# Kernel optimization log

Measured on AMD Instinct MI355X. Metric: run time of the kernel, lower is better.

## Reference

```python
import math
import jax, jax.numpy as jnp
from jax import lax

D_MODEL = 1024
BATCH = 1
SEQ = 16384
DEPTH = 2
DEC_BATCH = 32
DEC_SEQ = 4
PAST_LEN = 16384

HEAD_DIM = 64
D_ATT = D_MODEL // 2
N_ATT_HEADS = D_ATT // HEAD_DIM
D_RNN = D_MODEL - D_ATT
N_RNN_BLOCKS = 8
RNN_BLOCK = D_RNN // N_RNN_BLOCKS
CONV_WIDTH = 4
LRU_C = 8.0
DILATED_PATTERNS = ((128, 1), (512, 4), (2048, 16))
MAX_WINDOW = max(w for w, _ in DILATED_PATTERNS)
BAND = DILATED_PATTERNS[0][0] // DILATED_PATTERNS[0][1]
ROPE_THETA = 500000.0
ROT_DIM = HEAD_DIM // 4
D_FF = -(-8 * D_MODEL // (3 * 256)) * 256
D_IN = 3 * D_ATT + 2 * D_RNN
RMS_EPS = 1e-6


F32 = jnp.float32


def _rmsnorm(x, g):
    x32 = x.astype(F32)
    y = x32 * lax.rsqrt(jnp.mean(x32 * x32, axis=-1, keepdims=True) + RMS_EPS)
    return (y * g.astype(F32)).astype(x.dtype)


def _rope_partial(x, pos):
    half = ROT_DIM // 2
    inv = ROPE_THETA ** (-jnp.arange(half, dtype=F32) * 2.0 / ROT_DIM)
    ang = pos.astype(F32)[:, None] * inv[None, :]
    cos = jnp.cos(ang)[None, :, None, :]
    sin = jnp.sin(ang)[None, :, None, :]
    xr = x[..., :ROT_DIM].astype(F32)
    x1, x2 = xr[..., :half], xr[..., half:]
    rot = jnp.concatenate([x1 * cos - x2 * sin, x2 * cos + x1 * sin], axis=-1)
    return jnp.concatenate([rot.astype(x.dtype), x[..., ROT_DIM:]], axis=-1)


def _masked_softmax(s, valid):
    s = jnp.where(valid, s, -jnp.inf)
    m = jnp.max(s, axis=-1, keepdims=True)
    e = jnp.exp(s - m)
    den = jnp.sum(e, axis=-1, keepdims=True)
    return e / den, m[..., 0] + jnp.log(den[..., 0])


def _dilated_band_prompt(q, k, v, dil):
    B, S, H, E = q.shape
    span = dil * BAND
    Sp = -(-S // span) * span
    nb = Sp // span

    def blocks(t):
        t = jnp.pad(t, ((0, 0), (0, Sp - S), (0, 0), (0, 0)))
        return t.reshape(B, nb, BAND, dil, H, E)

    def with_prev(t):
        prev = jnp.pad(t, ((0, 0), (1, 0), (0, 0), (0, 0), (0, 0), (0, 0)))[:, :-1]
        return jnp.concatenate([prev, t], axis=2)

    qb = blocks(q)
    kk, vv = with_prev(blocks(k)), with_prev(blocks(v))
    s = jnp.einsum('bjarhe,bjcrhe->bjrhac', qb, kk) * (1.0 / math.sqrt(E))
    a = jnp.arange(BAND)[:, None]
    c = jnp.arange(2 * BAND)[None, :]
    dist = BAND + a - c
    band_ok = (dist >= 0) & (dist <= BAND)
    j = jnp.arange(nb)[:, None, None]
    valid = band_ok[None] & ((j > 0) | (c >= BAND)[None])
    p, lse = _masked_softmax(s, valid[None, :, None, None])
    o = jnp.einsum('bjrhac,bjcrhe->bjarhe', p, vv).reshape(B, Sp, H, E)[:, :S]
    lse = lse.transpose(0, 1, 4, 2, 3).reshape(B, Sp, H)[:, :S]
    return o, lse


def _dilated_gather_sample(q, kcat, vcat, dil, w_buf):
    B, T, H, E = q.shape
    i = jnp.arange(T)[:, None]
    mm = jnp.arange(BAND + 1)[None, :]
    idx = w_buf + i - dil * mm
    valid = idx >= 0
    idx = jnp.maximum(idx, 0)
    kg = kcat[:, idx]
    vg = vcat[:, idx]
    s = jnp.einsum('bthe,btmhe->bhtm', q, kg) * (1.0 / math.sqrt(E))
    p, lse = _masked_softmax(s, valid[None, None])
    o = jnp.einsum('bhtm,btmhe->bthe', p, vg)
    return o, lse.transpose(0, 2, 1)


def _merge_by_denominator(outs, lses):
    w = jax.nn.softmax(jnp.stack(lses, axis=0), axis=0)
    return jnp.sum(w[..., None] * jnp.stack(outs, axis=0), axis=0)


def _rglru(xc, h0, w_ga, b_ga, w_gx, b_gx, lam):
    B, T, _ = xc.shape
    x32 = xc.astype(F32)
    xb = x32.reshape(B, T, N_RNN_BLOCKS, RNN_BLOCK)
    r = jax.nn.sigmoid(jnp.einsum('btnc,ncd->btnd', xb, w_ga.astype(F32)).reshape(B, T, D_RNN) + b_ga.astype(F32))
    ig = jax.nn.sigmoid(jnp.einsum('btnc,ncd->btnd', xb, w_gx.astype(F32)).reshape(B, T, D_RNN) + b_gx.astype(F32))
    log_a = -LRU_C * r * jax.nn.softplus(-lam.astype(F32))
    a = jnp.exp(log_a)
    b = jnp.sqrt(-jnp.expm1(2.0 * log_a)) * (ig * x32)

    def step(h, ab):
        at, bt = ab
        h = at * h + bt
        return h, h

    h_last, hs = lax.scan(step, h0.astype(F32), (a.swapaxes(0, 1), b.swapaxes(0, 1)))
    return hs.swapaxes(0, 1), h_last


def _layer(x, pos, cache_k, cache_v, conv_state, h0,
           g1, w_in, conv_w, conv_b, w_ga, b_ga, w_gx, b_gx, lam, w_out,
           g2, w_fg, w_fu, w_fd, prompt):
    B, T, _ = x.shape
    hn = _rmsnorm(x, g1)
    z = hn @ w_in
    q, k, v, xr, yg = jnp.split(z, [D_ATT, 2 * D_ATT, 3 * D_ATT, 3 * D_ATT + D_RNN], axis=-1)
    q = _rope_partial(q.reshape(B, T, N_ATT_HEADS, HEAD_DIM), pos)
    k = _rope_partial(k.reshape(B, T, N_ATT_HEADS, HEAD_DIM), pos)
    v = v.reshape(B, T, N_ATT_HEADS, HEAD_DIM)
    q32 = q.astype(F32)
    if prompt:
        res = [_dilated_band_prompt(q32, k.astype(F32), v.astype(F32), d) for _, d in DILATED_PATTERNS]
        keep = min(MAX_WINDOW, T)
        new_k, new_v = k[:, T - keep:], v[:, T - keep:]
    else:
        w_buf = cache_k.shape[1]
        kcat = jnp.concatenate([cache_k, k], axis=1)
        vcat = jnp.concatenate([cache_v, v], axis=1)
        res = [_dilated_gather_sample(q32, kcat.astype(F32), vcat.astype(F32), d, w_buf) for _, d in DILATED_PATTERNS]
        new_k, new_v = kcat[:, T:], vcat[:, T:]
    att = _merge_by_denominator([o for o, _ in res], [l for _, l in res])
    att = att.astype(x.dtype).reshape(B, T, D_ATT)
    xpad = jnp.concatenate([conv_state, xr], axis=1)
    xc = sum(xpad[:, j:j + T] * conv_w[j] for j in range(CONV_WIDTH)) + conv_b
    new_conv = xpad[:, T:]
    hs, h_last = _rglru(xc, h0, w_ga, b_ga, w_gx, b_gx, lam)
    rnn = hs.astype(x.dtype) * jax.nn.gelu(yg, approximate=True)
    x = x + jnp.concatenate([att, rnn], axis=-1) @ w_out
    hf = _rmsnorm(x, g2)
    x = x + (jax.nn.silu(hf @ w_fg) * (hf @ w_fu)) @ w_fd
    return x, new_k, new_v, new_conv, h_last.astype(x.dtype)


def setup_inputs(seed: int = 0) -> dict:
    key = jax.random.key(seed)
    ks = jax.random.split(key, 24)
    w_buf = min(MAX_WINDOW, PAST_LEN)
    nrm = lambda k, shape, s: jax.random.normal(k, shape, F32) * s
    a0 = jax.random.uniform(ks[14], (DEPTH, D_RNN), F32, minval=0.9, maxval=0.999)
    sa = a0 ** (1.0 / LRU_C)
    return {
        "x_prompt": nrm(ks[0], (BATCH, SEQ, D_MODEL), 1.0),
        "x_sample": nrm(ks[1], (DEC_BATCH, DEC_SEQ, D_MODEL), 1.0),
        "cache_k": nrm(ks[2], (DEPTH, DEC_BATCH, w_buf, N_ATT_HEADS, HEAD_DIM), 1.0),
        "cache_v": nrm(ks[3], (DEPTH, DEC_BATCH, w_buf, N_ATT_HEADS, HEAD_DIM), 1.0),
        "state_conv": nrm(ks[4], (DEPTH, DEC_BATCH, CONV_WIDTH - 1, D_RNN), 1.0),
        "state_h": nrm(ks[5], (DEPTH, DEC_BATCH, D_RNN), 0.5),
        "norm1_g": 1.0 + nrm(ks[6], (DEPTH, D_MODEL), 0.01),
        "w_in": nrm(ks[7], (DEPTH, D_MODEL, D_IN), D_MODEL ** -0.5),
        "conv_w": nrm(ks[8], (DEPTH, CONV_WIDTH, D_RNN), CONV_WIDTH ** -0.5),
        "conv_b": nrm(ks[9], (DEPTH, D_RNN), 0.01),
        "w_gate_a": nrm(ks[10], (DEPTH, N_RNN_BLOCKS, RNN_BLOCK, RNN_BLOCK), RNN_BLOCK ** -0.5),
        "b_gate_a": nrm(ks[11], (DEPTH, D_RNN), 0.01),
        "w_gate_x": nrm(ks[12], (DEPTH, N_RNN_BLOCKS, RNN_BLOCK, RNN_BLOCK), RNN_BLOCK ** -0.5),
        "b_gate_x": nrm(ks[13], (DEPTH, D_RNN), 0.01),
        "lru_lambda": jnp.log(sa) - jnp.log1p(-sa),
        "w_out": nrm(ks[15], (DEPTH, D_MODEL, D_MODEL), D_MODEL ** -0.5),
        "norm2_g": 1.0 + nrm(ks[16], (DEPTH, D_MODEL), 0.01),
        "w_ffn_gate": nrm(ks[17], (DEPTH, D_MODEL, D_FF), D_MODEL ** -0.5),
        "w_ffn_up": nrm(ks[18], (DEPTH, D_MODEL, D_FF), D_MODEL ** -0.5),
        "w_ffn_down": nrm(ks[19], (DEPTH, D_FF, D_MODEL), D_FF ** -0.5),
        "final_norm_g": 1.0 + nrm(ks[20], (D_MODEL,), 0.01),
    }


def reference(x_prompt, x_sample, cache_k, cache_v, state_conv, state_h,
              norm1_g, w_in, conv_w, conv_b, w_gate_a, b_gate_a, w_gate_x, b_gate_x,
              lru_lambda, w_out, norm2_g, w_ffn_gate, w_ffn_up, w_ffn_down, final_norm_g):
    B, S, _ = x_prompt.shape
    T = x_sample.shape[1]
    pos_p = jnp.arange(S, dtype=jnp.int32)
    pos_s = PAST_LEN + jnp.arange(T, dtype=jnp.int32)
    xp, xs = x_prompt, x_sample
    pk, pv, pc, ph, sk, sv, sc, sh = [], [], [], [], [], [], [], []
    for l in range(DEPTH):
        w = (norm1_g[l], w_in[l], conv_w[l], conv_b[l], w_gate_a[l], b_gate_a[l],
             w_gate_x[l], b_gate_x[l], lru_lambda[l], w_out[l], norm2_g[l],
             w_ffn_gate[l], w_ffn_up[l], w_ffn_down[l])
        conv0 = jnp.zeros((B, CONV_WIDTH - 1, D_RNN), xp.dtype)
        h0 = jnp.zeros((B, D_RNN), xp.dtype)
        xp, k1, v1, c1, h1 = _layer(xp, pos_p, None, None, conv0, h0, *w, prompt=True)
        xs, k2, v2, c2, h2 = _layer(xs, pos_s, cache_k[l], cache_v[l], state_conv[l], state_h[l], *w, prompt=False)
        pk.append(k1); pv.append(v1); pc.append(c1); ph.append(h1)
        sk.append(k2); sv.append(v2); sc.append(c2); sh.append(h2)
    y_prompt = _rmsnorm(xp, final_norm_g)
    y_sample = _rmsnorm(xs, final_norm_g)
    return (y_prompt, y_sample,
            jnp.stack(pk), jnp.stack(pv), jnp.stack(pc), jnp.stack(ph),
            jnp.stack(sk), jnp.stack(sv), jnp.stack(sc), jnp.stack(sh))
```

## Files before the change

### kernel.hip

```cpp
#define MK_ONE_LAUNCH 1
#include <hip/hip_runtime.h>
#include <cstdio>
#include <cstdint>

namespace pg8 {
#define PG8_LAS __attribute__((address_space(3)))
typedef unsigned short bf16_t;
typedef short bf16x8 __attribute__((ext_vector_type(8)));
typedef float f32x4 __attribute__((ext_vector_type(4)));
typedef unsigned u32x4 __attribute__((ext_vector_type(4)));
constexpr int BM = 256, BK = 64, HALF = 128, HTB = HALF * BK * 2  , STAGE_BYTES = 8 * HTB, NXCD = 8, WGM = 8;

__host__ __device__ __forceinline__ int lds_byte(int r, int c) { const int st = (r >> 4) * 2 + (c >> 5), rr = r & 15, cc = c & 31, ob = rr * 64 + cc * 2; return st * 1024 + (ob ^ (((ob >> 9) & 1) << 5)); }
__host__ __device__ __forceinline__ void stage_rc(int b, int& R, int& C) { const int st = b / 1024, sb = b % 1024, swz = sb ^ (((sb >> 9) & 1) << 5); R = (st >> 1) * 16 + swz / 64; C = (st & 1) * 32 + (swz % 64) / 2; }
__host__ __device__ __forceinline__ int perm32(int rho) { const int n = rho >> 4, i = rho & 15; return 8 * (i >> 2) + 4 * n + (i & 3); }

struct Unit { int pm, pn; };
struct Gemm { const bf16_t* A; const bf16_t* Bt; int M, N, K; };

struct StaticOrder {
    int nM, nN, nwg, G, c;
    __host__ __device__ void init(int M, int N, int G_, int c_) { nM = M / BM; nN = N / BM; nwg = nM * nN; G = G_; c = c_; }
    __host__ __device__ bool next(int i, Unit& u) const {
        const long L = (long)i * G + c; if (L >= nwg) return false;
// ... 351 lines not shown
#pragma unroll
                    for (int e = 0; e < 4; ++e) { const float g = acc[ai][0][m][n][e] * rs, up = acc[ai][1][m][n][e] * rs; hv[4 * n + e] = g * up * sigmoidf_(g); }
                u32x4 w; w.x = cvtpk(hv[0], hv[1]); w.y = cvtpk(hv[2], hv[3]); w.z = cvtpk(hv[4], hv[5]); w.w = cvtpk(hv[6], hv[7]);
                *(u32x4*)(H + (size_t)row * DFF + c0) = w;
                asm volatile("" ::: "memory");
            }
        }
    }
};

#define XB_TMO      128
#define XB_XCNT(j)  (256  + 64 * (j))
#define XB_XSUB(j)  (1280 + 64 * (j))
#define XB_XGEN(j)  (2304 + 64 * (j))
#define XB_TOP      3328
#define XB_TOPGEN   3392
#define XCD_BAR_WORDS 3456
#define XB_SPIN_CAP (1u << 18)
__device__ __forceinline__ unsigned xb_ld(unsigned* p)              { return __hip_atomic_load(p, __ATOMIC_RELAXED, __HIP_MEMORY_SCOPE_AGENT); }
__device__ __forceinline__ unsigned xb_add(unsigned* p, unsigned v) { return __hip_atomic_fetch_add(p, v, __ATOMIC_RELAXED, __HIP_MEMORY_SCOPE_AGENT); }
__device__ __forceinline__ unsigned xb_xcc_id() { return (unsigned)__builtin_amdgcn_s_getreg((3 << 11) | 20) & 0xFu; }
#define XB_SPIN(cond, bar) do { unsigned _sp = 0; while (cond) { __builtin_amdgcn_s_sleep(1); \
    if ((++_sp & 255u) == 0u) { if (xb_ld(&(bar)[XB_TMO])) break; if (_sp > XB_SPIN_CAP) { atomicAdd(&(bar)[XB_TMO], 1u); break; } } } } while (0)
struct XcdBarrier { unsigned* bar; unsigned x; volatile LAS unsigned* st; };
__device__ __forceinline__ XcdBarrier xcd_barrier_post(unsigned* bar, volatile LAS unsigned* st) {
    XcdBarrier b; b.bar = bar; b.x = xb_xcc_id(); b.st = st;
    if (threadIdx.x == 0) (void)xb_add(&bar[XB_XCNT(b.x)], 1u);
    return b;
}
__device__ __forceinline__ void xcd_barrier_complete(unsigned* bar, unsigned x, unsigned& nloc, unsigned& nx) {
    const unsigned G = gridDim.x * gridDim.y * gridDim.z;
    unsigned sum, cnt, mine, sp = 0u;
    for (;;) {
        sum = 0u; cnt = 0u; mine = 0u;
#pragma unroll
        for (unsigned j = 0; j < 16; ++j) { const unsigned c = xb_ld(&bar[XB_XCNT(j)]); sum += c; cnt += (c > 0u) ? 1u : 0u; mine = (j == x) ? c : mine; }
        if (sum == G) break;
        __builtin_amdgcn_s_sleep(1);
        if ((++sp & 255u) == 0u) { if (xb_ld(&bar[XB_TMO])) break; if (sp > XB_SPIN_CAP) { atomicAdd(&bar[XB_TMO], 1u); break; } }
    }
    nloc = mine > 0u ? mine : 1u; nx = cnt > 0u ? cnt : 1u;
}
__device__ __forceinline__ void xcd_barrier(const XcdBarrier& b) {
    asm volatile("s_waitcnt vmcnt(0)" ::: "memory");
    __syncthreads();
    if (threadIdx.x == 0) {
        unsigned* bar = b.bar;
        __builtin_amdgcn_s_waitcnt(0);
        unsigned nloc = b.st[0], nx = b.st[1];
        if (nloc == 0u) { xcd_barrier_complete(bar, b.x, nloc, nx); b.st[0] = nloc; b.st[1] = nx; }
        const unsigned old = xb_add(&bar[XB_XSUB(b.x)], 1u);
        const unsigned gen = old / nloc;
        if (old + 1u == (gen + 1u) * nloc) {
            __builtin_amdgcn_fence(__ATOMIC_RELEASE, "agent");
            asm volatile("s_waitcnt vmcnt(0)" ::: "memory");
            const unsigned og = xb_add(&bar[XB_TOP], 1u);
            const unsigned tg = og / nx;
            if (og + 1u == (tg + 1u) * nx) xb_add(&bar[XB_TOPGEN], 1u);
            else XB_SPIN(xb_ld(&bar[XB_TOPGEN]) == tg, bar);
            __builtin_amdgcn_fence(__ATOMIC_ACQUIRE, "agent");
            xb_add(&bar[XB_XGEN(b.x)], 1u);
            asm volatile("s_waitcnt vmcnt(0)" ::: "memory");
        } else {
            XB_SPIN(xb_ld(&bar[XB_XGEN(b.x)]) == gen, bar);
            __builtin_amdgcn_fence(__ATOMIC_ACQUIRE, "agent");
            asm volatile("s_waitcnt vmcnt(0)" ::: "memory");
        }
    }
    __syncthreads();
}

__device__ __forceinline__ float wave_sum(float v) {
#pragma unroll
    for (int o = 1; o < 64; o <<= 1) v += __shfl_xor(v, o);
    return v;
}
__device__ __forceinline__ float wave_max(float v) {
#pragma unroll
    for (int o = 1; o < 64; o <<= 1) v = fmaxf(v, __shfl_xor(v, o));
    return v;
}
__device__ __forceinline__ void transpose_item(const float* W, int K, int N, bf16_t* WT, int item, const float* g, int rowmode, LAS float* scr, int lane) {
    const int nblk = N / 32, kb = item / nblk, nb = item % nblk, k0 = 64 * kb, n0 = 32 * nb;
#pragma unroll 8
    for (int i = 0; i < 32; ++i) { const int kk = 2 * i + (lane >> 5); float v = W[(size_t)(k0 + kk) * N + n0 + (lane & 31)]; if (g) v *= g[k0 + kk]; scr[kk * 33 + (lane & 31)] = v; }
    LDS_WAIT(); asm volatile("" ::: "memory");
    const int c = lane & 7;
#pragma unroll
    for (int j = 0; j < 4; ++j) { const int n = (lane >> 3) + 8 * j; const LAS float* s = scr + (8 * c) * 33 + n;
        u32x4 o; o.x = pk2(s[0 * 33], s[1 * 33]); o.y = pk2(s[2 * 33], s[3 * 33]); o.z = pk2(s[4 * 33], s[5 * 33]); o.w = pk2(s[6 * 33], s[7 * 33]);
        const int nn = n0 + n; int row;
        if (rowmode == 0) row = nn;
        else if (rowmode == 3) { const int d = nn & 63; row = (nn < 1024 && d < 16) ? ((nn & ~15) + 8 * ((d >> 2) & 1) + 4 * (d >> 3) + (d & 3)) : nn; }
        else row = 256 * (nn >> 7) + (nn & 127) + (rowmode == 2 ? 128 : 0);
        *(u32x4*)(WT + (size_t)row * K + k0 + 8 * c) = o; }
    LDS_WAIT(); asm volatile("" ::: "memory");
}
__device__ __forceinline__ void xrow_to_bf16(const float* xrow, bf16_t* orow, float* ssq16, int lane) {
    f32x4 v[4]; float s = 0.f;
    if (xrow) {
        const f32x4* xr = (const f32x4*)xrow + lane;
#pragma unroll
        for (int j = 0; j < 4; ++j) { v[j] = xr[64 * j]; s += (v[j].x * v[j].x + v[j].y * v[j].y) + (v[j].z * v[j].z + v[j].w * v[j].w); }
    } else {
#pragma unroll
        for (int j = 0; j < 4; ++j) v[j] = (f32x4){0.f, 0.f, 0.f, 0.f};
    }
    s = wave_sum(s);
    unsigned long long* o8 = (unsigned long long*)orow + lane;
#pragma unroll
    for (int j = 0; j < 4; ++j) o8[64 * j] = (unsigned long long)pk2(v[j].x, v[j].y) | ((unsigned long long)pk2(v[j].z, v[j].w) << 32);
    if (lane < 16) ssq16[lane] = (lane == 0) ? s : 0.f;
}
__device__ __forceinline__ void sincos_d(double x, float& c, float& s) {
    const double k = __builtin_rint(x * 0.6366197723675814);
    double r = __builtin_fma(-k, 1.5707963267948966, x); r = __builtin_fma(-k, 6.123233995736766e-17, r);
    const int q = ((int)k) & 3;
    const double r2 = r * r;
    double sp = -7.6471637318198164759e-13; sp = sp * r2 + 1.6059043836821614599e-10; sp = sp * r2 - 2.5052108385441718775e-08; sp = sp * r2 + 2.7557319223985890653e-06;
    sp = sp * r2 - 1.9841269841269841270e-04; sp = sp * r2 + 8.3333333333333333333e-03; sp = sp * r2 - 1.6666666666666666667e-01; const double sn = r + r * r2 * sp;
    double cp = 4.7794773323873852974e-14; cp = cp * r2 - 1.1470745597729724714e-11; cp = cp * r2 + 2.0876756987868098979e-09; cp = cp * r2 - 2.7557319223985890653e-07;
    cp = cp * r2 + 2.4801587301587301587e-05; cp = cp * r2 - 1.3888888888888888889e-03; cp = cp * r2 + 4.1666666666666666667e-02; cp = cp * r2 - 0.5; const double cn = 1.0 + r2 * cp;
    const double sv = (q == 0) ? sn : (q == 1) ? cn : (q == 2) ? -sn : -cn;
    const double cv = (q == 0) ? cn : (q == 1) ? -sn : (q == 2) ? -cn : sn;
    c = (float)cv; s = (float)sv;
}

__device__ __forceinline__ void phase_prologue(const Args& a, LAS unsigned char* lds) {
    const int tid = pg8::opaque_tid(), lane = tid & 63, wave = __builtin_amdgcn_readfirstlane(tid >> 6);
    const int G = gridDim.x, gw = blockIdx.x * 8 + wave, NGW = G * 8;
    LAS float* scr = (LAS float*)(lds + wave * 16384);
    unsigned char* ws = a.ws;
    constexpr int I_IN = (DM / 64) * (DIN / 32), I_OUT = (DM / 64) * (DM / 32), I_F = (DM / 64) * (DFF / 32), I_D = (DFF / 64) * (DM / 32);
    constexpr int I_LAYER = I_IN + I_OUT + 2 * I_F + I_D;
    for (int it = gw; it < NLAYER * I_LAYER; it += NGW) {
        const int l = it / I_LAYER; int r = it % I_LAYER;
        unsigned char* wl = ws + WS_W + (size_t)l * W_LAYER;
        if (r < I_IN) { transpose_item(a.in[7] + (size_t)l * DM * DIN, DM, DIN, (bf16_t*)(wl + W_IN), r, a.in[6] + l * DM, 3, scr, lane); continue; } r -= I_IN;
        if (r < I_OUT) { transpose_item(a.in[15] + (size_t)l * DM * DM, DM, DM, (bf16_t*)(wl + W_OUT), r, nullptr, 0, scr, lane); continue; } r -= I_OUT;
        if (r < I_F) { transpose_item(a.in[17] + (size_t)l * DM * DFF, DM, DFF, (bf16_t*)(wl + W_GU), r, a.in[16] + l * DM, 1, scr, lane); continue; } r -= I_F;
        if (r < I_F) { transpose_item(a.in[18] + (size_t)l * DM * DFF, DM, DFF, (bf16_t*)(wl + W_GU), r, a.in[16] + l * DM, 2, scr, lane); continue; } r -= I_F;
        transpose_item(a.in[19] + (size_t)l * DFF * DM, DFF, DM, (bf16_t*)(wl + W_FD), r, nullptr, 0, scr, lane);
    }
    {
        bf16_t* XBA = (bf16_t*)(ws + WS_XBA); float* ssq0 = (float*)(ws + WS_SSQP);
        for (int m = gw; m < MTOT; m += NGW) {
            const float* xr = (m < MP) ? (a.in[0] + (size_t)m * DM) : (m < MROWS) ? (a.in[1] + (size_t)(m - MP) * DM) : nullptr;
            xrow_to_bf16(xr, XBA + (size_t)m * DM, ssq0 + (size_t)m * 16, lane);
        }
    }
    const int gt = blockIdx.x * 512 + tid, NGT = G * 512;
    {
        float* rope = (float*)(ws + WS_ROPE);
        for (int e = gt; e < ROPE_ROWS * 8; e += NGT) {
            const int pos = e >> 3, i = e & 7;
            const double inv = (i == 0) ? 1.0 : (i == 1) ? 0.19392274474868576 : (i == 2) ? 0.03760603093086393 : (i == 3) ? 0.007292664737217109 :
                               (i == 4) ? 0.001414213562373095 : (i == 5) ? 0.0002742481756762073 : (i == 6) ? 5.318295896944988e-05 : 1.031338537721246e-05;
            float c, s; sincos_d((double)pos * inv, c, s);
            rope[(size_t)pos * 16 + i] = c; rope[(size_t)pos * 16 + 8 + i] = s;
        }
    }
    {
        bf16_t* wgt = (bf16_t*)(ws + WS_WGT);
        for (int e = gt; e < NLAYER * 2 * 8 * 64 * 64; e += NGT) {
            const int c = e & 63, d = (e >> 6) & 63, n = (e >> 12) & 7, gate = (e >> 15) & 1, l = e >> 16;
            const float* src = a.in[gate ? 12 : 10] + (size_t)((l * 8 + n) * 64 + c) * 64 + d;
            wgt[e] = (bf16_t)f2bf(*src);
        }
        float* sp = (float*)(ws + WS_SP);
        for (int e = gt; e < NLAYER * DR; e += NGT) { const float lam = a.in[14][e]; const float y = expf(-lam); sp[e] = (y < 0.03f) ? y * (1.0f - y * (0.5f - y * (0.33333333f - y * (0.25f - 0.2f * y)))) : logf(1.0f + y); }
    }
}

namespace cpy {
constexpr unsigned CPB = (unsigned)(WBUF - NT) * 2048u / 8192u;
constexpr unsigned NPIECE = 2u * NLAYER * NB * CPB;
constexpr unsigned NCHUNKS = NPIECE / 2u;
static_assert((WBUF - NT) * 2048 % 8192 == 0 && NPIECE % 2 == 0, "copy chunking");
constexpr int CW_COPYQ = 20480;
constexpr int LDS_NEXT = MISC_OFF + 128;
struct Bg {
    const float* ck; const float* cv; float* out; unsigned* q; LAS unsigned char* lds;
    struct Regs { f32x4 v[16]; unsigned id, nxt; };
    __device__ __forceinline__ void addr(unsigned p, const char*& src, char*& dst) const {
        const unsigned t = p / (NLAYER * NB * CPB), r = p - t * (NLAYER * NB * CPB), blk = r / CPB, k = r - blk * CPB;
        src = (const char*)(t ? cv : ck) + (size_t)blk * (WBUF * 2048u) + NT * 2048u + (size_t)k * 8192u;
        dst = (char*)(out + (t ? O_SV : O_SK)) + (size_t)blk * (WBUF * 2048u) + (size_t)k * 8192u;
    }
    __device__ __forceinline__ void init() const {}
    __device__ __forceinline__ void begin(Regs& r) const {
        const int tid = pg8::opaque_tid(), lane = tid & 63, w = __builtin_amdgcn_readfirstlane(tid >> 6);
        const unsigned k = (unsigned)__builtin_amdgcn_readfirstlane(((volatile LAS unsigned*)(lds + LDS_NEXT))[w]);
        r.id = (blockIdx.x * 8u + (unsigned)w) + k * (gridDim.x * 8u); r.nxt = k + 1u;
        if (r.id < NCHUNKS) {
#pragma unroll
            for (int h = 0; h < 2; ++h) { const char* s; char* d; addr(2u * r.id + h, s, d);
#pragma unroll
                for (int i = 0; i < 8; ++i) r.v[8 * h + i] = __builtin_nontemporal_load((const f32x4*)(s + i * 1024) + lane); }
        }
    }
    __device__ __forceinline__ void end(Regs& r) const {
        const int tid = pg8::opaque_tid(), lane = tid & 63, w = __builtin_amdgcn_readfirstlane(tid >> 6);
        if (r.id < NCHUNKS) {
#pragma unroll
            for (int h = 0; h < 2; ++h) { const char* s; char* d; addr(2u * r.id + h, s, d);
#pragma unroll
                for (int i = 0; i < 8; ++i) __builtin_nontemporal_store(r.v[8 * h + i], (f32x4*)(d + i * 1024) + lane); }
            if (lane == 0) ((LAS unsigned*)(lds + LDS_NEXT))[w] = r.nxt;
        }
    }
    __device__ __forceinline__ void drain() const {
        Regs r;
        for (;;) { begin(r); if (r.id >= NCHUNKS) break; end(r); LDS_WAIT(); }
    }
};
}

namespace att {
constexpr int KCH = 6144;
constexpr int K_OFF = 0, V_OFF = 8 * KCH, VHALF = 384 * 64, WS_OFF = V_OFF + 2 * VHALF, OST_OFF = WS_OFF + 8 * 256, LDS_END = OST_OFF + 8 * 4096;
static_assert(LDS_END <= MISC_OFF, "attention LDS map");
typedef short v4i16_t __attribute__((ext_vector_type(4)));
__device__ __forceinline__ s16x4 vtr(const LAS unsigned char* p) { return __builtin_bit_cast(s16x4, __builtin_amdgcn_ds_read_tr16_b64_v4i16((LAS v4i16_t*)p)); }
__device__ __forceinline__ int crow(int r, int hi) { return (r & 3) + 8 * (r >> 2) + 4 * hi; }

template <class Bg> __device__ __forceinline__ void unit(LAS unsigned char* lds, const bf16_t* Q, const bf16_t* K, const bf16_t* V, bf16_t* O, float* LSE, int dsh, int r, int jb, int h, const Bg& B) {
    const int tid = pg8::opaque_tid(), lane = tid & 63, r32 = lane & 31, hi = lane >> 5;
    const int w = __builtin_amdgcn_readfirstlane(tid >> 6);
    const int i0 = jb * 256, kb = i0 - 128;
#pragma unroll
    for (int t = 0; t < 6; ++t) {
        int idx = kb + 64 * t + lane; idx = idx < 0 ? 0 : idx;
        const size_t tok = ((size_t)idx << dsh) + r;
        __builtin_amdgcn_global_load_lds((const unsigned*)(K + tok * 512 + h * 64 + w * 8), (LAS unsigned*)(lds + K_OFF + w * KCH + t * 1024), 16, 0, 0);
    }
#pragma unroll
    for (int t = 0; t < 6; ++t) {
        const int p = w * 6 + t, dh = p / 24, rg = p % 24;
        int idx = kb + 16 * rg + (lane >> 2); idx = idx < 0 ? 0 : idx;
        const size_t tok = ((size_t)idx << dsh) + r;
        __builtin_amdgcn_global_load_lds((const unsigned*)(V + tok * 512 + h * 64 + dh * 32 + (lane & 3) * 8), (LAS unsigned*)(lds + V_OFF + dh * VHALF + rg * 1024), 16, 0, 0);
    }
    const size_t qtok = ((size_t)(i0 + 32 * w + r32) << dsh) + r;
    bf16x8 qr[4];
#pragma unroll
    for (int d0 = 0; d0 < 4; ++d0) qr[d0] = *(const bf16x8*)(Q + qtok * 512 + h * 64 + d0 * 16 + hi * 8);
    VM_WAIT();
    __syncthreads();
    typename Bg::Regs bgr; B.begin(bgr);
    f32x16 p[5];
#pragma unroll
    for (int s = 0; s < 5; ++s) {
        const LAS unsigned char* kp = lds + K_OFF + hi * KCH + (32 * (w + s) + r32) * 16;
        f32x16 acc = {0.f, 0.f, 0.f, 0.f, 0.f, 0.f, 0.f, 0.f, 0.f, 0.f, 0.f, 0.f, 0.f, 0.f, 0.f, 0.f};
#pragma unroll
        for (int d0 = 0; d0 < 4; ++d0) { const bf16x8 kf = *(const LAS bf16x8*)(kp + d0 * 2 * KCH); acc = __builtin_amdgcn_mfma_f32_32x32x16_bf16(kf, qr[d0], acc, 0, 0, 0); }
        p[s] = acc;
    }
    const float NEG = -INFINITY;
#pragma unroll
    for (int rr = 0; rr < 16; ++rr) { const int kk = crow(rr, hi); if (kk < r32) p[0][rr] = NEG; if (kk > r32) p[4][rr] = NEG; }
    if (jb == 0) {
#pragma unroll
        for (int s = 0; s < 4; ++s) if (w + s <= 3) {
#pragma unroll
            for (int rr = 0; rr < 16; ++rr) p[s][rr] = NEG; }
    }
    float mx = p[4][0];
#pragma unroll
    for (int s = 0; s < 5; ++s)
#pragma unroll
        for (int rr = 0; rr < 16; ++rr) mx = fmaxf(mx, p[s][rr]);
    mx = fmaxf(mx, __shfl_xor(mx, 32));
    float ls = 0.f;
#pragma unroll
    for (int s = 0; s < 5; ++s)
#pragma unroll
        for (int rr = 0; rr < 16; ++rr) { const float e = fexp2(p[s][rr] - mx); p[s][rr] = e; ls += e; }
    ls += __shfl_xor(ls, 32);
    f32x16 o[2];
    o[0] = (f32x16){0.f, 0.f, 0.f, 0.f, 0.f, 0.f, 0.f, 0.f, 0.f, 0.f, 0.f, 0.f, 0.f, 0.f, 0.f, 0.f}; o[1] = o[0];
    const LAS unsigned char* vb = lds + V_OFF + ((lane >> 4) & 1) * 32 + (lane & 3) * 8 + (4 * hi + ((lane & 15) >> 2)) * 64;
#pragma unroll
    for (int s = 0; s < 5; ++s)
#pragma unroll
        for (int ks = 0; ks < 2; ++ks) {
            u32x4 pw; pw.x = cvtpk(p[s][8 * ks + 0], p[s][8 * ks + 1]); pw.y = cvtpk(p[s][8 * ks + 2], p[s][8 * ks + 3]); pw.z = cvtpk(p[s][8 * ks + 4], p[s][8 * ks + 5]); pw.w = cvtpk(p[s][8 * ks + 6], p[s][8 * ks + 7]);
            const bf16x8 pa = __builtin_bit_cast(bf16x8, pw);
            const LAS unsigned char* vrow = vb + (32 * (w + s) + 16 * ks) * 64;
#pragma unroll
            for (int d0 = 0; d0 < 2; ++d0) {
// ... 396 lines not shown
        const bf16_t* ap = Hs + (size_t)(16 * w + i) * DFF + ks * 352 + 8 * kq;
        const bf16_t* bp = Wt + (size_t)(32 * ns + i) * DFF + ks * 352 + 8 * kq;
        bf16x8 af[11], b0[11], b1[11];
#pragma unroll
        for (int s = 0; s < 11; ++s) { af[s] = *(const bf16x8*)(ap + 32 * s); b0[s] = *(const bf16x8*)(bp + 32 * s); b1[s] = *(const bf16x8*)(bp + (size_t)16 * DFF + 32 * s); }
        f32x4 c0 = {0.f, 0.f, 0.f, 0.f}, c1 = c0;
#pragma unroll
        for (int s = 0; s < 11; ++s) { c0 = __builtin_amdgcn_mfma_f32_16x16x32_bf16(af[s], b0[s], c0, 0, 0, 0); c1 = __builtin_amdgcn_mfma_f32_16x16x32_bf16(af[s], b1[s], c1, 0, 0, 0); }
        float* o = ACC + (size_t)ks * MS * DM + (size_t)(16 * w + 4 * kq) * DM + 32 * ns + i;
#pragma unroll
        for (int r = 0; r < 4; ++r) { o[(size_t)r * DM] = c0[r]; o[(size_t)r * DM + 16] = c1[r]; }
    }
}
__device__ __forceinline__ void sample_final(const Args& a) {
    unsigned char* ws = a.ws;
    const int tid = pg8::opaque_tid(), lane = tid & 63, wave = tid >> 6;
    const bf16_t* XB = (const bf16_t*)(ws + WS_XBB) + (size_t)MP * DM; const float* ACC = (const float*)(ws + WS_ACC);
    const float* gf = a.in[20];
    for (int s = blockIdx.x * 8 + wave; s < MS; s += gridDim.x * 8) {
        f32x4 v[4]; float ss = 0.f;
#pragma unroll
        for (int j = 0; j < 2; ++j) {
            const u32x4 xw = *((const u32x4*)(XB + (size_t)s * DM) + lane + 64 * j);
            v[2 * j] = (f32x4){__builtin_bit_cast(float, xw.x << 16), __builtin_bit_cast(float, xw.x & 0xffff0000u), __builtin_bit_cast(float, xw.y << 16), __builtin_bit_cast(float, xw.y & 0xffff0000u)};
            v[2 * j + 1] = (f32x4){__builtin_bit_cast(float, xw.z << 16), __builtin_bit_cast(float, xw.z & 0xffff0000u), __builtin_bit_cast(float, xw.w << 16), __builtin_bit_cast(float, xw.w & 0xffff0000u)};
#pragma unroll
            for (int ks = 0; ks < 8; ++ks) { const f32x4* ap = (const f32x4*)(ACC + (size_t)ks * MS * DM + (size_t)s * DM) + 2 * lane + 128 * j; v[2 * j] += ap[0]; v[2 * j + 1] += ap[1]; }
            ss += (v[2 * j].x * v[2 * j].x + v[2 * j].y * v[2 * j].y) + (v[2 * j].z * v[2 * j].z + v[2 * j].w * v[2 * j].w) + (v[2 * j + 1].x * v[2 * j + 1].x + v[2 * j + 1].y * v[2 * j + 1].y) + (v[2 * j + 1].z * v[2 * j + 1].z + v[2 * j + 1].w * v[2 * j + 1].w);
        }
        ss = wave_sum(ss);
        const float rs = 1.0f / sqrtf(ss * (1.0f / DM) + RMS_EPS);
#pragma unroll
        for (int j = 0; j < 2; ++j) { f32x4* o = (f32x4*)(a.out + O_YS + (size_t)s * DM) + 2 * lane + 128 * j; const f32x4* gp = (const f32x4*)gf + 2 * lane + 128 * j; o[0] = v[2 * j] * rs * gp[0]; o[1] = v[2 * j + 1] * rs * gp[1]; }
    }
}

constexpr int N_PHASES = 16;
#ifndef MK_ONE_LAUNCH
#define MK_ONE_LAUNCH 1
#endif

__global__ void __launch_bounds__(512, 2) mk_fwd(Args a_unused) {
    extern __shared__ __attribute__((aligned(16))) unsigned char lds_raw[];
    LAS unsigned char* lds = (LAS unsigned char*)lds_raw;
    { const int tid0 = threadIdx.x; for (int u = tid0; u < (LDS_BYTES - MISC_OFF) / 4; u += 512) ((LAS unsigned*)(lds + MISC_OFF))[u] = 0u; }
    __syncthreads();
#ifndef REPM
#define REPM 0
#endif
#define NREP(b) (((REPM >> (b)) & 1) ? 2 : 1)
#define IN(k) phase_on(k)
#define MAKE_BG(a) const cpy::Bg bg{a.in[2], a.in[3], a.out, (unsigned*)(a.ws + WS_CTL) + cpy::CW_COPYQ, lds}
#if MK_ONE_LAUNCH
    { XcdBarrier b0 = xcd_barrier_post((unsigned*)((unsigned char*)kargs()->ws + WS_CTL) + CW_BAR, (volatile LAS unsigned*)(lds + MISC_OFF + 32)); (void)b0; }
#define SEAM(k) do { if (IN(k) && IN((k) + 1)) { XcdBarrier b_; b_.bar = (unsigned*)((unsigned char*)kargs()->ws + WS_CTL) + CW_BAR; b_.x = xb_xcc_id(); b_.st = (volatile LAS unsigned*)(lds + MISC_OFF + 32); xcd_barrier(b_); } } while (0)
#else
#define SEAM(k) do { } while (0)
#endif
    const int bid = (int)blockIdx.x, G = (int)gridDim.x;

#define S_G1(jj, R) do { pg8::Gemm g{(const bf16_t*)(ws + WS_XBA) + (size_t)MP * DM, (const bf16_t*)(wl + W_IN), 256, DIN, DM}; PanelOrder S{jj, R, DIN / 256}; \
        fill_rstd_table(lds, (const float*)(ws + WS_SSQP + (size_t)(l == 0 ? 0 : 2) * SSQP_STRIDE) + (size_t)MP * 16, S); EpiG1 E{lds, ws, a.out, l, MP, true}; \
        pg8::gemm_phase<EpiG1, PanelOrder, true, true>(lds, g, S, E); } while (0)
#define S_G2(jj, R) do { pg8::Gemm g{(const bf16_t*)(ws + WS_MIX) + (size_t)MP * DM, (const bf16_t*)(wl + W_OUT), 256, DM, DM}; PanelOrder S{jj, R, DM / 256}; \
        EpiRes E{l == 0 ? a.in[0] : nullptr, a.in[1], (const bf16_t*)(ws + WS_XBA), (bf16_t*)(ws + WS_XBB), (float*)(ws + WS_SSQP + (size_t)(l == 0 ? 1 : 3) * SSQP_STRIDE), MP, true}; \
        pg8::gemm_phase<EpiRes, PanelOrder, true, true>(lds, g, S, E); } while (0)
#define S_G3(jj, R) do { pg8::Gemm g{(const bf16_t*)(ws + WS_XBB) + (size_t)MP * DM, (const bf16_t*)(wl + W_GU), 256, NGU, DM}; PanelOrder S{jj, R, NGU / 256}; \
        fill_rstd_table(lds, (const float*)(ws + WS_SSQP + (size_t)(l == 0 ? 1 : 3) * SSQP_STRIDE) + (size_t)MP * 16, S); EpiG3 E{lds, (bf16_t*)(ws + WS_H), MP, true}; \
        pg8::gemm_phase<EpiG3, PanelOrder, true, true>(lds, g, S, E); } while (0)
#define S_G4(jj, R, LL) do { unsigned char* wl4_ = ws + WS_W + (size_t)(LL) * W_LAYER; pg8::Gemm g{(const bf16_t*)(ws + WS_H) + (size_t)MP * DFF, (const bf16_t*)(wl4_ + W_FD), 256, DM, DFF}; PanelOrder S{jj, R, DM / 256}; \
        EpiRes E{nullptr, nullptr, (const bf16_t*)(ws + WS_XBB), (bf16_t*)(ws + WS_XBA), (float*)(ws + WS_SSQP + (size_t)((LL) == 0 ? 2 : 4) * SSQP_STRIDE), MP, true}; \
        pg8::gemm_phase<EpiRes, PanelOrder, true, true>(lds, g, S, E); } while (0)

    if (IN(0)) for (int rep_ = 0; rep_ < NREP(0); ++rep_) { LOAD_ARGS(a); MAKE_BG(a); bg.init(); phase_prologue(a, lds); SEAM(0); }
#ifdef DBG_EXTRA_BARRIERS
    for (int eb_ = 0; eb_ < DBG_EXTRA_BARRIERS; ++eb_) { SEAM(0); }
#endif

    for (int l = 0; l < NLAYER; ++l) {
        const int pb = 1 + 6 * l;
        if (IN(pb)) for (int rep_ = 0; rep_ < NREP(1); ++rep_) {
            LOAD_ARGS(a); MAKE_BG(a); unsigned char* ws = a.ws; unsigned char* wl = ws + WS_W + (size_t)l * W_LAYER;
            const int jr = (bid >= G - 8) ? bid - (G - 8) : -1;
            if (bid < G - 8) {
                pg8::Gemm g{(const bf16_t*)(ws + WS_XBA), (const bf16_t*)(wl + W_IN), MP, DIN, DM}; pg8::StaticOrder S; S.init(MP, DIN, G - 8, bid);
                fill_rstd_table(lds, (const float*)(ws + WS_SSQP + (size_t)(l == 0 ? 0 : 2) * SSQP_STRIDE), S);
                EpiG1 E{lds, ws, a.out, l, 0, false};
                pg8::gemm_phase<EpiG1, pg8::StaticOrder, true, true>(lds, g, S, E);
            }
            if (l == 0) { S_G1(jr, 8); }
            if (l == 1) { S_G4(jr, 8, 0); }
            SEAM(pb);
        }
        if (IN(pb + 1)) for (int rep_ = 0; rep_ < NREP(2); ++rep_) {
            LOAD_ARGS(a); MAKE_BG(a); unsigned char* ws = a.ws; unsigned char* wl = ws + WS_W + (size_t)l * W_LAYER;
            const int R = (l == 0) ? 0 : 10, Gp = G - R;
            if (bid < Gp) {
                for (int r2_ = 0; r2_ < NREP(8); ++r2_) for (int t = bid; t < rg::NCHUNK; t += Gp) rg::task(lds, a, l, t);
                if (l == 0 && bid >= 64 && bid < 64 + NB) srglru_task(lds, a, l, bid - 64);
                __syncthreads();
                for (int r2_ = 0; r2_ < NREP(10); ++r2_) for (int u = bid; u < 1536; u += Gp) {
                    const int g = u >> 9, rem = u & 511, h = rem & 7, rj = rem >> 3;
                    const int dsh = 2 * g, bpc = 64 >> dsh, r = rj / bpc, jb = rj % bpc;
                    att::unit(lds, (const bf16_t*)(ws + WS_Q), (const bf16_t*)(ws + WS_K), (const bf16_t*)(ws + WS_V),
                              (bf16_t*)(ws + WS_OG + (size_t)g * OG_STRIDE), (float*)(ws + WS_LSE) + (size_t)g * MP * 8, dsh, r, jb, h, bg);
                }
                __syncthreads();
                if (l == 0) for (int r2_ = 0; r2_ < NREP(11); ++r2_) for (int t = bid; t < NB * NH; t += Gp) sat::task(lds, a, l, t >> 3, t & 7);
            }
            if (l == 1) { S_G1(bid >= Gp ? bid - Gp : -1, 10); }
            SEAM(pb + 1);
        }
        if (IN(pb + 2)) for (int rep_ = 0; rep_ < NREP(3); ++rep_) {
            LOAD_ARGS(a); MAKE_BG(a); unsigned char* ws = a.ws; unsigned char* wl = ws + WS_W + (size_t)l * W_LAYER;
            const int R = (l == 0) ? 4 : 0, Gp = G - R;
            if (bid < Gp) {
                if (l == 1) { if (bid < NB) srglru_task(lds, a, l, bid); __syncthreads(); for (int t = bid; t < NB * NH; t += Gp) sat::task(lds, a, l, t >> 3, t & 7); }
                phase_fin(a, l, bid, Gp);
            }
            if (l == 0) { S_G2(bid >= Gp ? bid - Gp : -1, 4); }
            SEAM(pb + 2);
        }
        if (IN(pb + 3)) for (int rep_ = 0; rep_ < NREP(4); ++rep_) {
            LOAD_ARGS(a); MAKE_BG(a); unsigned char* ws = a.ws; unsigned char* wl = ws + WS_W + (size_t)l * W_LAYER;
            pg8::Gemm g{(const bf16_t*)(ws + WS_MIX), (const bf16_t*)(wl + W_OUT), MP, DM, DM}; pg8::StaticOrder S; S.init(MP, DM, G, bid);
            EpiRes E{l == 0 ? a.in[0] : nullptr, a.in[1], (const bf16_t*)(ws + WS_XBA), (bf16_t*)(ws + WS_XBB), (float*)(ws + WS_SSQP + (size_t)(l == 0 ? 1 : 3) * SSQP_STRIDE), 0, false};
            pg8::gemm_phase<EpiRes, pg8::StaticOrder, true, true>(lds, g, S, E);
            SEAM(pb + 3);
        }
        if (IN(pb + 4)) for (int rep_ = 0; rep_ < NREP(5); ++rep_) {
            LOAD_ARGS(a); MAKE_BG(a); unsigned char* ws = a.ws; unsigned char* wl = ws + WS_W + (size_t)l * W_LAYER;
            const int jr = (bid >= G - 8) ? bid - (G - 8) : -1;
            if (bid < G - 8) {
                pg8::Gemm g{(const bf16_t*)(ws + WS_XBB), (const bf16_t*)(wl + W_GU), MP, NGU, DM}; pg8::StaticOrder S; S.init(MP, NGU, G - 8, bid);
                fill_rstd_table(lds, (const float*)(ws + WS_SSQP + (size_t)(l == 0 ? 1 : 3) * SSQP_STRIDE), S);
                EpiG3 E{lds, (bf16_t*)(ws + WS_H), 0, false};
                pg8::gemm_phase<EpiG3, pg8::StaticOrder, true, true>(lds, g, S, E);
            }
            if (l == 0) { S_G3(jr, 8); }
            if (l == 1) { S_G2(jr, 8); }
            SEAM(pb + 4);
        }
        if (IN(pb + 5)) for (int rep_ = 0; rep_ < NREP(6); ++rep_) {
            LOAD_ARGS(a); MAKE_BG(a); unsigned char* ws = a.ws; unsigned char* wl = ws + WS_W + (size_t)l * W_LAYER;
            pg8::Gemm g{(const bf16_t*)(ws + WS_H), (const bf16_t*)(wl + W_FD), MP, DM, DFF}; pg8::StaticOrder S; S.init(MP, DM, G, bid);
            EpiRes E{nullptr, nullptr, (const bf16_t*)(ws + WS_XBB), (bf16_t*)(ws + WS_XBA), (float*)(ws + WS_SSQP + (size_t)(l == 0 ? 2 : 4) * SSQP_STRIDE), 0, false};
            pg8::gemm_phase<EpiRes, pg8::StaticOrder, true, true>(lds, g, S, E);
            SEAM(pb + 5);
        }
    }
    if (IN(13)) {
        LOAD_ARGS(a); MAKE_BG(a); unsigned char* ws = a.ws; const int l = 1; unsigned char* wl = ws + WS_W + (size_t)l * W_LAYER;
        if (bid < G - 22) phase_final(a, bid, G - 22);
        { S_G3(bid >= G - 22 ? bid - (G - 22) : -1, 22); }
        SEAM(13);
    }
    if (IN(14)) { LOAD_ARGS(a); skinny_down(a, 1); SEAM(14); }
    if (IN(15)) { LOAD_ARGS(a); MAKE_BG(a); sample_final(a); bg.drain(); }
#undef IN
#undef SEAM
}

extern "C" void kernel_launch(void* const* d_in, const int* in_sizes, int n_in, void* d_out, int out_size, void* d_ws, size_t ws_size, hipStream_t stream) {
    static int grid = 0;
    if (grid == 0) {
        if (n_in != 21 || (size_t)out_size != O_END || ws_size < WS_END) { fprintf(stderr, "kernel_launch: unexpected shapes (n_in %d, out %d, ws %zu); nothing launched\n", n_in, out_size, ws_size); grid = -1; return; }
        int dev = 0, cus = 0, per_cu = 0;
        if (hipGetDevice(&dev) != hipSuccess || hipDeviceGetAttribute(&cus, hipDeviceAttributeMultiprocessorCount, dev) != hipSuccess) { grid = -1; return; }
        if (hipFuncSetAttribute((const void*)mk_fwd, hipFuncAttributeMaxDynamicSharedMemorySize, LDS_BYTES) != hipSuccess) { fprintf(stderr, "kernel_launch: hipFuncSetAttribute failed\n"); grid = -1; return; }
        if (hipOccupancyMaxActiveBlocksPerMultiprocessor(&per_cu, (const void*)mk_fwd, 512, LDS_BYTES) != hipSuccess || per_cu < 1) { fprintf(stderr, "kernel_launch: occupancy query says %d blocks per CU\n", per_cu); }
        (void)hipGetLastError();
        grid = cus;
    }
    if (grid < 0) return;
    hipMemsetAsync((char*)d_ws + WS_CTL, 0, CTL_ZERO_BYTES, stream);
    Args a{};
    for (int i = 0; i < 21; ++i) a.in[i] = (const float*)d_in[i];
    a.out = (float*)d_out; a.ws = (unsigned char*)d_ws;
#if MK_ONE_LAUNCH
    a.ph_lo = 0; a.ph_hi = N_PHASES;
    hipLaunchKernelGGL(mk_fwd, dim3(grid), dim3(512), LDS_BYTES, stream, a);
#else
    for (int p = 0; p < N_PHASES; ++p) { a.ph_lo = p; a.ph_hi = p + 1; hipLaunchKernelGGL(mk_fwd, dim3(grid), dim3(512), LDS_BYTES, stream, a); }
#endif
}
```

Measured before the change: 1.556 ms.

## Offload layer-1 weight conversion and cache copies to dedicated workgroups during GEMMs

The prologue now converts only layer-0 weights. Layer-1 weight transposition and fixed quotas of the KV-cache window copy are moved onto a reserved set of workgroups that run beside the G1 and G3 GEMM phases. The piggyback copy mechanism starts after those streamed chunks, and the transpose load is vectorised to f32x4 reads. This aims to shorten the serial prologue and hide copy traffic behind compute, at the cost of fewer workgroups for the GEMMs.

```diff
diff --git a/kernel.hip b/kernel.hip
--- a/kernel.hip
+++ b/kernel.hip
@@ -457,8 +457,13 @@
 }
 __device__ __forceinline__ void transpose_item(const float* W, int K, int N, bf16_t* WT, int item, const float* g, int rowmode, LAS float* scr, int lane) {
     const int nblk = N / 32, kb = item / nblk, nb = item % nblk, k0 = 64 * kb, n0 = 32 * nb;
-#pragma unroll 8
-    for (int i = 0; i < 32; ++i) { const int kk = 2 * i + (lane >> 5); float v = W[(size_t)(k0 + kk) * N + n0 + (lane & 31)]; if (g) v *= g[k0 + kk]; scr[kk * 33 + (lane & 31)] = v; }
+    {
+        f32x4 v[8]; float gk[8];
+#pragma unroll
+        for (int i = 0; i < 8; ++i) { const int kk = (lane >> 3) + 8 * i; v[i] = *(const f32x4*)(W + (size_t)(k0 + kk) * N + n0 + 4 * (lane & 7)); gk[i] = g ? g[k0 + kk] : 1.0f; }
+#pragma unroll
+        for (int i = 0; i < 8; ++i) { const int kk = (lane >> 3) + 8 * i; LAS float* d = scr + kk * 33 + 4 * (lane & 7); d[0] = v[i][0] * gk[i]; d[1] = v[i][1] * gk[i]; d[2] = v[i][2] * gk[i]; d[3] = v[i][3] * gk[i]; }
+    }
     LDS_WAIT(); asm volatile("" ::: "memory");
     const int c = lane & 7;
 #pragma unroll
@@ -501,22 +506,26 @@
     c = (float)cv; s = (float)sv;
 }
 
+constexpr int WCV_I_IN = (DM / 64) * (DIN / 32), WCV_I_OUT = (DM / 64) * (DM / 32), WCV_I_F = (DM / 64) * (DFF / 32), WCV_I_D = (DFF / 64) * (DM / 32);
+constexpr int WCV_I_LAYER = WCV_I_IN + WCV_I_OUT + 2 * WCV_I_F + WCV_I_D, WCV_TOTAL = NLAYER * WCV_I_LAYER, WCV_FIRST = WCV_I_LAYER;
+__device__ __forceinline__ void weight_convert_items(const Args& a, LAS float* scr, int it0, int it1, int gw, int ngw, int lane) {
+    unsigned char* ws = a.ws;
+    for (int it = it0 + gw; it < it1; it += ngw) {
+        const int l = it / WCV_I_LAYER; int r = it % WCV_I_LAYER;
+        unsigned char* wl = ws + WS_W + (size_t)l * W_LAYER;
+        if (r < WCV_I_IN) { transpose_item(a.in[7] + (size_t)l * DM * DIN, DM, DIN, (bf16_t*)(wl + W_IN), r, a.in[6] + l * DM, 3, scr, lane); continue; } r -= WCV_I_IN;
+        if (r < WCV_I_OUT) { transpose_item(a.in[15] + (size_t)l * DM * DM, DM, DM, (bf16_t*)(wl + W_OUT), r, nullptr, 0, scr, lane); continue; } r -= WCV_I_OUT;
+        if (r < WCV_I_F) { transpose_item(a.in[17] + (size_t)l * DM * DFF, DM, DFF, (bf16_t*)(wl + W_GU), r, a.in[16] + l * DM, 1, scr, lane); continue; } r -= WCV_I_F;
+        if (r < WCV_I_F) { transpose_item(a.in[18] + (size_t)l * DM * DFF, DM, DFF, (bf16_t*)(wl + W_GU), r, a.in[16] + l * DM, 2, scr, lane); continue; } r -= WCV_I_F;
+        transpose_item(a.in[19] + (size_t)l * DFF * DM, DFF, DM, (bf16_t*)(wl + W_FD), r, nullptr, 0, scr, lane);
+    }
+}
 __device__ __forceinline__ void phase_prologue(const Args& a, LAS unsigned char* lds) {
     const int tid = pg8::opaque_tid(), lane = tid & 63, wave = __builtin_amdgcn_readfirstlane(tid >> 6);
     const int G = gridDim.x, gw = blockIdx.x * 8 + wave, NGW = G * 8;
     LAS float* scr = (LAS float*)(lds + wave * 16384);
     unsigned char* ws = a.ws;
-    constexpr int I_IN = (DM / 64) * (DIN / 32), I_OUT = (DM / 64) * (DM / 32), I_F = (DM / 64) * (DFF / 32), I_D = (DFF / 64) * (DM / 32);
-    constexpr int I_LAYER = I_IN + I_OUT + 2 * I_F + I_D;
-    for (int it = gw; it < NLAYER * I_LAYER; it += NGW) {
-        const int l = it / I_LAYER; int r = it % I_LAYER;
-        unsigned char* wl = ws + WS_W + (size_t)l * W_LAYER;
-        if (r < I_IN) { transpose_item(a.in[7] + (size_t)l * DM * DIN, DM, DIN, (bf16_t*)(wl + W_IN), r, a.in[6] + l * DM, 3, scr, lane); continue; } r -= I_IN;
-        if (r < I_OUT) { transpose_item(a.in[15] + (size_t)l * DM * DM, DM, DM, (bf16_t*)(wl + W_OUT), r, nullptr, 0, scr, lane); continue; } r -= I_OUT;
-        if (r < I_F) { transpose_item(a.in[17] + (size_t)l * DM * DFF, DM, DFF, (bf16_t*)(wl + W_GU), r, a.in[16] + l * DM, 1, scr, lane); continue; } r -= I_F;
-        if (r < I_F) { transpose_item(a.in[18] + (size_t)l * DM * DFF, DM, DFF, (bf16_t*)(wl + W_GU), r, a.in[16] + l * DM, 2, scr, lane); continue; } r -= I_F;
-        transpose_item(a.in[19] + (size_t)l * DFF * DM, DFF, DM, (bf16_t*)(wl + W_FD), r, nullptr, 0, scr, lane);
-    }
+    weight_convert_items(a, scr, 0, WCV_FIRST, gw, NGW, lane);
     {
         bf16_t* XBA = (bf16_t*)(ws + WS_XBA); float* ssq0 = (float*)(ws + WS_SSQP);
         for (int m = gw; m < MTOT; m += NGW) {
@@ -552,6 +561,19 @@
 constexpr unsigned NPIECE = 2u * NLAYER * NB * CPB;
 constexpr unsigned NCHUNKS = NPIECE / 2u;
 static_assert((WBUF - NT) * 2048 % 8192 == 0 && NPIECE % 2 == 0, "copy chunking");
+#ifndef CPQ_G1A
+#define CPQ_G1A 8u
+#endif
+#ifndef CPQ_G1B
+#define CPQ_G1B 20u
+#endif
+#ifndef CPQ_G3
+#define CPQ_G3 24u
+#endif
+constexpr unsigned BG_G1_WGS = 32, BG_G3_WGS = 8;
+constexpr unsigned Q_G1A = CPQ_G1A, Q_G1B = CPQ_G1B, Q_G3 = CPQ_G3;
+constexpr unsigned C1 = BG_G1_WGS * 8u * Q_G1A, C2 = C1 + BG_G3_WGS * 8u * Q_G3, C3 = C2 + BG_G1_WGS * 8u * Q_G1B, PIGGY0 = C3 + BG_G3_WGS * 8u * Q_G3;
+static_assert(PIGGY0 <= NCHUNKS, "copy quotas");
 constexpr int CW_COPYQ = 20480;
 constexpr int LDS_NEXT = MISC_OFF + 128;
 struct Bg {
@@ -566,7 +588,7 @@
     __device__ __forceinline__ void begin(Regs& r) const {
         const int tid = pg8::opaque_tid(), lane = tid & 63, w = __builtin_amdgcn_readfirstlane(tid >> 6);
         const unsigned k = (unsigned)__builtin_amdgcn_readfirstlane(((volatile LAS unsigned*)(lds + LDS_NEXT))[w]);
-        r.id = (blockIdx.x * 8u + (unsigned)w) + k * (gridDim.x * 8u); r.nxt = k + 1u;
+        r.id = PIGGY0 + (blockIdx.x * 8u + (unsigned)w) + k * (gridDim.x * 8u); r.nxt = k + 1u;
         if (r.id < NCHUNKS) {
 #pragma unroll
             for (int h = 0; h < 2; ++h) { const char* s; char* d; addr(2u * r.id + h, s, d);
@@ -582,6 +604,33 @@
 #pragma unroll
                 for (int i = 0; i < 8; ++i) __builtin_nontemporal_store(r.v[8 * h + i], (f32x4*)(d + i * 1024) + lane); }
             if (lane == 0) ((LAS unsigned*)(lds + LDS_NEXT))[w] = r.nxt;
+        }
+    }
+    __device__ __forceinline__ void stream(unsigned c0, unsigned n) const {
+        const int lane = pg8::opaque_tid() & 63;
+        for (unsigned c = c0; c < c0 + n && c < NCHUNKS; c += 2) {
+            const bool two = (c + 1 < c0 + n) && (c + 1 < NCHUNKS);
+            f32x4 va[16], vb[16];
+#pragma unroll
+            for (int h = 0; h < 2; ++h) { const char* s; char* d; addr(2u * c + h, s, d);
+#pragma unroll
+                for (int i = 0; i < 8; ++i) va[8 * h + i] = __builtin_nontemporal_load((const f32x4*)(s + i * 1024) + lane); }
+            if (two) {
+#pragma unroll
+                for (int h = 0; h < 2; ++h) { const char* s; char* d; addr(2u * (c + 1) + h, s, d);
+#pragma unroll
+                    for (int i = 0; i < 8; ++i) vb[8 * h + i] = __builtin_nontemporal_load((const f32x4*)(s + i * 1024) + lane); }
+            }
+#pragma unroll
+            for (int h = 0; h < 2; ++h) { const char* s; char* d; addr(2u * c + h, s, d);
+#pragma unroll
+                for (int i = 0; i < 8; ++i) __builtin_nontemporal_store(va[8 * h + i], (f32x4*)(d + i * 1024) + lane); }
+            if (two) {
+#pragma unroll
+                for (int h = 0; h < 2; ++h) { const char* s; char* d; addr(2u * (c + 1) + h, s, d);
+#pragma unroll
+                    for (int i = 0; i < 8; ++i) __builtin_nontemporal_store(vb[8 * h + i], (f32x4*)(d + i * 1024) + lane); }
+            }
         }
     }
     __device__ __forceinline__ void drain() const {
@@ -1144,11 +1193,17 @@
         if (IN(pb)) for (int rep_ = 0; rep_ < NREP(1); ++rep_) {
             LOAD_ARGS(a); MAKE_BG(a); unsigned char* ws = a.ws; unsigned char* wl = ws + WS_W + (size_t)l * W_LAYER;
             const int jr = (bid >= G - 8) ? bid - (G - 8) : -1;
-            if (bid < G - 8) {
-                pg8::Gemm g{(const bf16_t*)(ws + WS_XBA), (const bf16_t*)(wl + W_IN), MP, DIN, DM}; pg8::StaticOrder S; S.init(MP, DIN, G - 8, bid);
+            const int NBG = (int)cpy::BG_G1_WGS, GP = G - 8 - NBG;
+            if (bid < GP) {
+                pg8::Gemm g{(const bf16_t*)(ws + WS_XBA), (const bf16_t*)(wl + W_IN), MP, DIN, DM}; pg8::StaticOrder S; S.init(MP, DIN, GP, bid);
                 fill_rstd_table(lds, (const float*)(ws + WS_SSQP + (size_t)(l == 0 ? 0 : 2) * SSQP_STRIDE), S);
                 EpiG1 E{lds, ws, a.out, l, 0, false};
                 pg8::gemm_phase<EpiG1, pg8::StaticOrder, true, true>(lds, g, S, E);
+            }
+            if (bid >= GP && bid < G - 8) {
+                const int tb = pg8::opaque_tid(), wv = __builtin_amdgcn_readfirstlane(tb >> 6), bw = (bid - GP) * 8 + wv;
+                if (l == 0) weight_convert_items(a, (LAS float*)(lds + wv * 16384), WCV_FIRST, WCV_TOTAL, bw, NBG * 8, tb & 63);
+                if (l == 0) bg.stream((unsigned)bw * cpy::Q_G1A, cpy::Q_G1A); else bg.stream(cpy::C2 + (unsigned)bw * cpy::Q_G1B, cpy::Q_G1B);
             }
             if (l == 0) { S_G1(jr, 8); }
             if (l == 1) { S_G4(jr, 8, 0); }
@@ -1193,11 +1248,16 @@
         if (IN(pb + 4)) for (int rep_ = 0; rep_ < NREP(5); ++rep_) {
             LOAD_ARGS(a); MAKE_BG(a); unsigned char* ws = a.ws; unsigned char* wl = ws + WS_W + (size_t)l * W_LAYER;
             const int jr = (bid >= G - 8) ? bid - (G - 8) : -1;
-            if (bid < G - 8) {
-                pg8::Gemm g{(const bf16_t*)(ws + WS_XBB), (const bf16_t*)(wl + W_GU), MP, NGU, DM}; pg8::StaticOrder S; S.init(MP, NGU, G - 8, bid);
+            const int NBG = (int)cpy::BG_G3_WGS, GP = G - 8 - NBG;
+            if (bid < GP) {
+                pg8::Gemm g{(const bf16_t*)(ws + WS_XBB), (const bf16_t*)(wl + W_GU), MP, NGU, DM}; pg8::StaticOrder S; S.init(MP, NGU, GP, bid);
                 fill_rstd_table(lds, (const float*)(ws + WS_SSQP + (size_t)(l == 0 ? 1 : 3) * SSQP_STRIDE), S);
                 EpiG3 E{lds, (bf16_t*)(ws + WS_H), 0, false};
                 pg8::gemm_phase<EpiG3, pg8::StaticOrder, true, true>(lds, g, S, E);
+            }
+            if (bid >= GP && bid < G - 8) {
+                const int tb = pg8::opaque_tid(), wv = __builtin_amdgcn_readfirstlane(tb >> 6), bw = (bid - GP) * 8 + wv;
+                bg.stream((l == 0 ? cpy::C1 : cpy::C3) + (unsigned)bw * cpy::Q_G3, cpy::Q_G3);
             }
             if (l == 0) { S_G3(jr, 8); }
             if (l == 1) { S_G2(jr, 8); }
```

Result: faster. 1.475 ms (-5.2%).
